# Kernel tuning notes

Hardware: AMD Instinct MI355X
Metric: run time of the kernel (lower is better)

Reference implementation:

```python
import math
import jax, jax.numpy as jnp
from jax import lax

D_MODEL = 1024
BATCH = 8
SEQ = 8192
DEPTH = 2
DEC_BATCH = 32
DEC_SEQ = 16
PAST_LEN = 2048

CHUNK = 64
Q_BLOCK = 128
DA_HEADS = 8
DA_HEAD_DIM = 64
DA_K_ROW = 2 * DA_HEAD_DIM
DA_V_DIM = 2 * DA_HEAD_DIM
ROPE_DIM = DA_HEAD_DIM // 4
ROPE_THETA = 500000.0
GLA_HEADS = 4
GLA_DK = D_MODEL // 2 // GLA_HEADS
GLA_DV = D_MODEL // GLA_HEADS
GLA_RANK = 16
GLA_GATE_NORM = 16.0
D_FF = 2816
CONV_W = 3
EPS = 1e-6
DA_QK = DA_HEADS * 2 * DA_HEAD_DIM
DA_V = DA_HEADS * DA_V_DIM
GLA_QK = GLA_HEADS * GLA_DK
GLA_V = GLA_HEADS * GLA_DV
D_IN = 2 * DA_QK + DA_V + 2 * GLA_QK + 2 * GLA_V + GLA_RANK + 2 * D_MODEL


def _rmsnorm(x, w):
    xf = x.astype(jnp.float32)
    y = xf * lax.rsqrt(jnp.mean(xf * xf, axis=-1, keepdims=True) + EPS)
    return (y * w.astype(jnp.float32)).astype(x.dtype)


def _rope(x, pos):
    half = ROPE_DIM // 2
    inv = ROPE_THETA ** (-jnp.arange(half, dtype=jnp.float32) * 2.0 / ROPE_DIM)
    ang = pos.astype(jnp.float32)[:, None] * inv[None, :]
    cos = jnp.cos(ang)[None, :, None, None, :].astype(x.dtype)
    sin = jnp.sin(ang)[None, :, None, None, :].astype(x.dtype)
    x1 = x[..., :half]
    x2 = x[..., half:ROPE_DIM]
    return jnp.concatenate([x1 * cos - x2 * sin, x2 * cos + x1 * sin, x[..., ROPE_DIM:]], axis=-1)


def _diff_weights(s, lam):
    p = jax.nn.softmax(s, axis=-1)
    return p[:, :, 0] - lam * p[:, :, 1]


def _diff_attn_prompt(q, k, v, lam):
    B, S = q.shape[0], q.shape[1]
    nb = S // Q_BLOCK
    qb = jnp.moveaxis(q.reshape(B, nb, Q_BLOCK, DA_HEADS, 2, DA_HEAD_DIM), 1, 0)
    kpos = jnp.arange(S)
    vf = v.astype(jnp.float32)
    scale = DA_HEAD_DIM ** -0.5

    def block(args):
        qi, bi = args
        s = jnp.einsum('bqhcd,bkhcd->bhcqk', qi, k).astype(jnp.float32) * scale
        qpos = bi * Q_BLOCK + jnp.arange(Q_BLOCK)
        limit = (qpos // CHUNK + 1) * CHUNK
        mask = kpos[None, :] < limit[:, None]
        s = jnp.where(mask, s, -jnp.inf)
        w = _diff_weights(s, lam)
        return jnp.einsum('bhqk,bkhd->bqhd', w, vf)

    o = lax.map(block, (qb, jnp.arange(nb)))
    return jnp.moveaxis(o, 0, 1).reshape(B, S, DA_HEADS, DA_V_DIM)


def _diff_attn_sample(q, k_all, v_all, lam):
    s = jnp.einsum('bqhcd,bkhcd->bhcqk', q, k_all).astype(jnp.float32) * (DA_HEAD_DIM ** -0.5)
    w = _diff_weights(s, lam)
    return jnp.einsum('bhqk,bkhd->bqhd', w, v_all.astype(jnp.float32))


def _gla_chunk(S, inp):
    q, k, v, g = inp
    C = q.shape[2]
    b = jnp.cumsum(g, axis=2)
    o_inter = jnp.einsum('bhtk,bhkv->bhtv', q * jnp.exp(b), S)
    causal = jnp.tril(jnp.ones((C, C), dtype=bool))
    rel = b[:, :, :, None, :] - b[:, :, None, :, :]
    decay = jnp.exp(jnp.where(causal[:, :, None], rel, -jnp.inf))
    A = jnp.sum(q[:, :, :, None, :] * k[:, :, None, :, :] * decay, axis=-1)
    o = o_inter + jnp.einsum('bhts,bhsv->bhtv', A, v)
    b_last = b[:, :, -1:, :]
    S_new = (jnp.exp(b_last[:, :, 0, :])[..., None] * S
             + jnp.einsum('bhsk,bhsv->bhkv', k * jnp.exp(b_last - b), v))
    return S_new, o


def _gla(q, k, v, g, S0):
    B, H, L = q.shape[0], q.shape[1], q.shape[2]
    C = CHUNK if L % CHUNK == 0 else L
    n = L // C

    def split(t):
        return jnp.moveaxis(t.reshape(B, H, n, C, t.shape[-1]), 2, 0)

    S, o = lax.scan(_gla_chunk, S0, (split(q), split(k), split(v), split(g)))
    o = jnp.moveaxis(o, 0, 2).reshape(B, H, L, GLA_DV)
    return o, S


def _layer(x, pos, kv_past, S0, conv_past, li, w_in, w_gk2, b_gk2, lq1, lk1, lq2, lk2,
           da_norm_w, gla_norm_w, w_o, pre_mix_w, post_mix_w, pre_ffn_w, post_ffn_w,
           w_up, conv_w, conv_b, w_down):
    B, L = x.shape[0], x.shape[1]
    f32 = jnp.float32
    xn = _rmsnorm(x, pre_mix_w)
    proj = xn @ w_in
    sizes = (DA_QK, DA_QK, DA_V, GLA_QK, GLA_QK, GLA_V, GLA_V, GLA_RANK, D_MODEL)
    cuts = []
    acc = 0
    for sz in sizes:
        acc += sz
        cuts.append(acc)
    qa, ka, va, qg, kg, vg, rg, lr, ga, gb = jnp.split(proj, cuts, axis=-1)

    qa = _rope(qa.reshape(B, L, DA_HEADS, 2, DA_HEAD_DIM), pos)
    ka = _rope(ka.reshape(B, L, DA_HEADS, 2, DA_HEAD_DIM), pos)
    va = va.reshape(B, L, DA_HEADS, DA_V_DIM)
    lam_init = 0.8 - 0.6 * math.exp(-0.3 * li)
    lam = (jnp.exp(jnp.sum(lq1.astype(f32) * lk1.astype(f32)))
           - jnp.exp(jnp.sum(lq2.astype(f32) * lk2.astype(f32))) + lam_init)
    if kv_past is None:
        oa = _diff_attn_prompt(qa, ka, va, lam)
    else:
        k_past, v_past = kv_past
        P = k_past.shape[1]
        k_all = jnp.concatenate(
            [k_past.reshape(B, P, DA_HEADS, 2, DA_HEAD_DIM).astype(ka.dtype), ka], axis=1)
        v_all = jnp.concatenate([v_past.astype(va.dtype), va], axis=1)
        oa = _diff_attn_sample(qa, k_all, v_all, lam)
    oa = (_rmsnorm(oa, da_norm_w) * (1.0 - lam_init)).reshape(B, L, D_MODEL).astype(x.dtype)
    new_k = ka.reshape(B, L, DA_HEADS, DA_K_ROW)
    new_v = va

    def heads(t, d):
        return t.reshape(B, L, GLA_HEADS, d).transpose(0, 2, 1, 3).astype(f32)

    gk = jax.nn.log_sigmoid((lr @ w_gk2 + b_gk2).astype(f32)) / GLA_GATE_NORM
    og, S_new = _gla(heads(qg, GLA_DK) * (GLA_DK ** -0.5), heads(kg, GLA_DK),
                     heads(vg, GLA_DV), heads(gk, GLA_DK), S0.astype(f32))
    og = og.transpose(0, 2, 1, 3)
    og = _rmsnorm(og, gla_norm_w) * jax.nn.silu(rg.astype(f32)).reshape(B, L, GLA_HEADS, GLA_DV)
    ob = og.reshape(B, L, D_MODEL).astype(x.dtype)

    merged = jax.nn.sigmoid(ga) * oa + jax.nn.sigmoid(gb) * ob
    h = x + _rmsnorm(merged @ w_o, post_mix_w)

    hn = _rmsnorm(h, pre_ffn_w)
    u, g = jnp.split(hn @ w_up, [D_FF], axis=-1)
    gpad = jnp.concatenate([conv_past.astype(g.dtype), g], axis=1)
    gc = conv_b + sum(conv_w[j] * gpad[:, j:j + L] for j in range(CONV_W))
    ffn = (jax.nn.gelu(gc, approximate=True) * u) @ w_down
    out = h + _rmsnorm(ffn, post_ffn_w)
    return out, new_k, new_v, S_new, gpad[:, -(CONV_W - 1):]


def setup_inputs(seed: int = 0) -> dict:
    key = jax.random.key(seed)
    ks = jax.random.split(key, 32)
    nrm = jax.random.normal
    f32 = jnp.float32
    return {
        "x_prompt": nrm(ks[0], (BATCH, SEQ, D_MODEL), f32),
        "x_sample": nrm(ks[1], (DEC_BATCH, DEC_SEQ, D_MODEL), f32),
        "cache_k": nrm(ks[2], (DEPTH, DEC_BATCH, PAST_LEN, DA_HEADS, DA_K_ROW), f32),
        "cache_v": nrm(ks[3], (DEPTH, DEC_BATCH, PAST_LEN, DA_HEADS, DA_V_DIM), f32),
        "state_gla": nrm(ks[4], (DEPTH, DEC_BATCH, GLA_HEADS, GLA_DK, GLA_DV), f32),
        "state_conv": nrm(ks[5], (DEPTH, DEC_BATCH, CONV_W - 1, D_FF), f32),
        "w_in": nrm(ks[6], (DEPTH, D_MODEL, D_IN), f32) * D_MODEL ** -0.5,
        "w_gk2": nrm(ks[7], (DEPTH, GLA_RANK, GLA_QK), f32) * GLA_RANK ** -0.5,
        "b_gk2": nrm(ks[8], (DEPTH, GLA_QK), f32) * 0.1,
        "lambda_q1": nrm(ks[9], (DEPTH, DA_HEAD_DIM), f32) * 0.1,
        "lambda_k1": nrm(ks[10], (DEPTH, DA_HEAD_DIM), f32) * 0.1,
        "lambda_q2": nrm(ks[11], (DEPTH, DA_HEAD_DIM), f32) * 0.1,
        "lambda_k2": nrm(ks[12], (DEPTH, DA_HEAD_DIM), f32) * 0.1,
        "da_norm_w": 1.0 + 0.05 * nrm(ks[13], (DEPTH, DA_V_DIM), f32),
        "gla_norm_w": 1.0 + 0.05 * nrm(ks[14], (DEPTH, GLA_DV), f32),
        "w_o": nrm(ks[15], (DEPTH, D_MODEL, D_MODEL), f32) * D_MODEL ** -0.5,
        "pre_mix_w": 1.0 + 0.05 * nrm(ks[16], (DEPTH, D_MODEL), f32),
        "post_mix_w": 1.0 + 0.05 * nrm(ks[17], (DEPTH, D_MODEL), f32),
        "pre_ffn_w": 1.0 + 0.05 * nrm(ks[18], (DEPTH, D_MODEL), f32),
        "post_ffn_w": 1.0 + 0.05 * nrm(ks[19], (DEPTH, D_MODEL), f32),
        "w_up": nrm(ks[20], (DEPTH, D_MODEL, 2 * D_FF), f32) * D_MODEL ** -0.5,
        "conv_w": nrm(ks[21], (DEPTH, CONV_W, D_FF), f32) * CONV_W ** -0.5,
        "conv_b": nrm(ks[22], (DEPTH, D_FF), f32) * 0.02,
        "w_down": nrm(ks[23], (DEPTH, D_FF, D_MODEL), f32) * D_FF ** -0.5,
    }


def reference(x_prompt, x_sample, cache_k, cache_v, state_gla, state_conv,
              w_in, w_gk2, b_gk2, lambda_q1, lambda_k1, lambda_q2, lambda_k2,
              da_norm_w, gla_norm_w, w_o, pre_mix_w, post_mix_w, pre_ffn_w, post_ffn_w,
              w_up, conv_w, conv_b, w_down):
    B, S = x_prompt.shape[0], x_prompt.shape[1]
    L = x_sample.shape[1]
    P = cache_k.shape[2]
    pos_p = jnp.arange(S)
    pos_s = P + jnp.arange(L)
    hp, hs = x_prompt, x_sample
    kp_l, vp_l, sp_l, cp_l = [], [], [], []
    ks_l, vs_l, ss_l, cs_l = [], [], [], []
    for li in range(DEPTH):
        params = (w_in[li], w_gk2[li], b_gk2[li], lambda_q1[li], lambda_k1[li],
                  lambda_q2[li], lambda_k2[li], da_norm_w[li], gla_norm_w[li], w_o[li],
                  pre_mix_w[li], post_mix_w[li], pre_ffn_w[li], post_ffn_w[li],
                  w_up[li], conv_w[li], conv_b[li], w_down[li])
        S0_p = jnp.zeros((B, GLA_HEADS, GLA_DK, GLA_DV), jnp.float32)
        conv0_p = jnp.zeros((B, CONV_W - 1, D_FF), x_prompt.dtype)
        hp, kp, vp, sp, cp = _layer(hp, pos_p, None, S0_p, conv0_p, li, *params)
        hs, kn, vn, sn, cn = _layer(hs, pos_s, (cache_k[li], cache_v[li]),
                                    state_gla[li], state_conv[li], li, *params)
        kp_l.append(kp); vp_l.append(vp); sp_l.append(sp); cp_l.append(cp)
        ks_l.append(kn); vs_l.append(vn); ss_l.append(sn.astype(state_gla.dtype)); cs_l.append(cn)
    return (hp, hs,
            jnp.stack(kp_l), jnp.stack(vp_l), jnp.stack(sp_l), jnp.stack(cp_l),
            jnp.stack(ks_l), jnp.stack(vs_l), jnp.stack(ss_l), jnp.stack(cs_l))
```

## Files before the change

### kernel.hip

```cpp
#include <hip/hip_runtime.h>
#include <cstdio>
#include <cstdint>
#include <cmath>
__device__ __forceinline__ int opaque_tid() { int t = threadIdx.x; asm volatile("" : "+v"(t)); return t; }
namespace pg8 {
#define PG8_LAS __attribute__((address_space(3)))
typedef unsigned short bf16_t;
typedef short bf16x8 __attribute__((ext_vector_type(8)));
typedef float f32x4 __attribute__((ext_vector_type(4)));
typedef unsigned u32x4 __attribute__((ext_vector_type(4)));
constexpr int BM = 256, BK = 64, HALF = 128, HTB = HALF * BK * 2  , STAGE_BYTES = 8 * HTB, NXCD = 8, WGM = 8;

__host__ __device__ __forceinline__ int lds_byte(int r, int c) { const int st = (r >> 4) * 2 + (c >> 5), rr = r & 15, cc = c & 31, ob = rr * 64 + cc * 2; return st * 1024 + (ob ^ (((ob >> 9) & 1) << 5)); }
__host__ __device__ __forceinline__ void stage_rc(int b, int& R, int& C) { const int st = b / 1024, sb = b % 1024, swz = sb ^ (((sb >> 9) & 1) << 5); R = (st >> 1) * 16 + swz / 64; C = (st & 1) * 32 + (swz % 64) / 2; }
__host__ __device__ __forceinline__ int perm32(int rho) { const int n = rho >> 4, i = rho & 15; return 8 * (i >> 2) + 4 * n + (i & 3); }

struct Unit { int pm, pn; };
struct Gemm { const __attribute__((address_space(1))) bf16_t* A; const __attribute__((address_space(1))) bf16_t* Bt; int M, N, K; };

struct StaticOrder {
    int nM, nN, nwg, G, c;
    __host__ __device__ void init(int M, int N, int G_, int c_) { nM = M / BM; nN = N / BM; nwg = nM * nN; G = G_; c = c_; }
    __host__ __device__ bool next(int i, Unit& u) const {
        const long L = (long)i * G + c; if (L >= nwg) return false;
// ... 462 lines not shown
            if (hi == 0) wsf[r32] = f; \
            LDS_WAIT(); \
            _Pragma("unroll") for (int r = 0; r < 16; ++r) { const float fr_ = wsf[crow(r, hi)]; \
                _Pragma("unroll") for (int d = 0; d < 4; ++d) o[d][r] *= fr_; } } \
        float ls = 0.f; \
        _Pragma("unroll") for (int r = 0; r < 16; ++r) { p0[r] = __builtin_amdgcn_exp2f(p0[r] - mrow); p1[r] = __builtin_amdgcn_exp2f(p1[r] - mrow); ls += p0[r] + p1[r]; } \
        lrow += ls; \
        { u32x4 x; \
          x.x = pk2(p0[0], p0[1]); x.y = pk2(p0[2], p0[3]); x.z = pk2(p0[4], p0[5]); x.w = pk2(p0[6], p0[7]); pw[0] = __builtin_bit_cast(bf16x8, x); \
          x.x = pk2(p0[8], p0[9]); x.y = pk2(p0[10], p0[11]); x.z = pk2(p0[12], p0[13]); x.w = pk2(p0[14], p0[15]); pw[1] = __builtin_bit_cast(bf16x8, x); \
          x.x = pk2(p1[0], p1[1]); x.y = pk2(p1[2], p1[3]); x.z = pk2(p1[4], p1[5]); x.w = pk2(p1[6], p1[7]); pw[2] = __builtin_bit_cast(bf16x8, x); \
          x.x = pk2(p1[8], p1[9]); x.y = pk2(p1[10], p1[11]); x.z = pk2(p1[12], p1[13]); x.w = pk2(p1[14], p1[15]); pw[3] = __builtin_bit_cast(bf16x8, x); } \
    } while (0)
#define ATT_Y(bo) do { const LAS unsigned char* vb_ = lds + (bo) + vfo; \
        _Pragma("unroll") for (int d = 0; d < 4; ++d) { \
            _Pragma("unroll") for (int ks = 0; ks < 4; ++ks) { const s16x4 lo_ = tr16(vb_ + d * 4096 + ks * 1024), hh_ = tr16(vb_ + d * 4096 + ks * 1024 + 512); \
                o[d] = MFMA32(pw[ks], cat8(lo_, hh_), o[d]); } \
            __builtin_amdgcn_sched_barrier(0); } } while (0)
#define ATT_DMA(t, bufo) do { const size_t kr0 = (size_t)b * SEQ + 64 * (t); \
        _Pragma("unroll") for (int i = 0; i < 2; ++i) { const int p = w + 8 * i; \
            glds16(Kb + (kr0 + lane) * 1024 + h * 128 + p * 8, (unsigned)__builtin_amdgcn_readfirstlane((int)(lds0 + (bufo) + p * 1024))); \
            glds16(Vb + (kr0 + 16 * (p & 3) + vrow_l) * 1024 + h * 128 + 32 * (p >> 2) + 8 * vpc, (unsigned)__builtin_amdgcn_readfirstlane((int)(lds0 + (bufo) + 16384 + p * 1024))); } } while (0)
    const unsigned lds0 = (unsigned)(size_t)lds;
    if (MODE == 0) { ATT_DMA(0, 0); VM_WAIT(); } else { ATT_LOAD(0); ATT_STORE(0); }
    __syncthreads();
    const int kfo = (8 * comp + hi) * 1024 + r32 * 16;
    const int vfo = 16384 + ((lane >> 4) & 1) * 32 + (lane & 3) * 8 + (4 * hi + ((lane & 15) >> 2)) * 64;
    int b_prev = 0, b_cur = 0, b_next = 32768;
    const int NI = (MODE == 0) ? NT + 1 : NT;
    for (int i = 0; i < NI; ++i) {
        if (i + 1 < NT) { if (MODE == 0) { ATT_DMA(i + 1, b_next); } else { ATT_LOAD(i + 1); } }
        if (half == 0) { if (i < my_nt) { ATT_X(i, b_cur); ATT_Y(b_cur); } }
        else if (MODE == 0) { if (i >= 1) ATT_Y(b_prev); if (i < NT) ATT_X(i, b_cur); }
        if (MODE == 1 && i + 1 < NT) ATT_STORE(b_next);
        if (MODE == 0) VM_WAIT();
        __syncthreads();
        b_prev = b_cur; b_cur = b_next; b_next = (b_next == 65536) ? 0 : b_next + 32768;
    }
#undef ATT_LOAD
#undef ATT_STORE
#undef ATT_DMA
#undef ATT_X
#undef ATT_Y
    const bool active = (MODE == 0) || (rg == 0);
    if (active) {
        const float lt = sum32x(lrow);
        if (hi == 0) wsf[32 + r32] = lt;
        LDS_WAIT();
#pragma unroll
        for (int r = 0; r < 16; ++r) { const float il = frcp(wsf[32 + crow(r, hi)]);
#pragma unroll
            for (int d = 0; d < 4; ++d) o[d][r] *= il; }
    }
    LAS float* X = (LAS float*)lds;
    if (active && comp == 1) {
#pragma unroll
        for (int d = 0; d < 4; ++d)
#pragma unroll
            for (int r = 0; r < 16; ++r) X[((rg * 4 + d) * 16 + r) * 64 + lane] = o[d][r];
    }
    __syncthreads();
    if (active && comp == 0) {
        float nw[4];
#pragma unroll
        for (int d = 0; d < 4; ++d) nw[d] = normw[32 * d + r32];
#pragma unroll
        for (int r = 0; r < 16; ++r) {
            float ss = 0.f;
#pragma unroll
            for (int d = 0; d < 4; ++d) { const float x = o[d][r] - lam * X[((rg * 4 + d) * 16 + r) * 64 + lane]; o[d][r] = x; ss += x * x; }
            ss = half_sum(ss);
            const float rs = onem * frsq(ss * (1.0f / 128.0f) + EPS);
            const int rr = crow(r, hi);
            if (MODE == 0 || rr < 16) {
                GAS bf16* op = O + (orow0 + rr) * 1024 + h * 128 + r32;
#pragma unroll
                for (int d = 0; d < 4; ++d) op[32 * d] = f2bf(o[d][r] * rs * nw[d]);
            }
        }
    }
    __syncthreads();
}

constexpr int G_QET = 0, G_KET = 24576, G_KDT = 49152, G_VIM = 67584, G_AM = 100352, G_TOT = 109568, G_DV = 113664, G_SSQ = 114176, G_END = 116224;
static_assert(G_END <= RING_BYTES, "gla lds");
struct GlaP { const GAS bf16* QG; const GAS bf16* KG; const GAS bf16* VG; const GAS bf16* GK; const GAS bf16* RG; const GAS bf16* GA; const GAS bf16* GB; const GAS bf16* OA; GAS bf16* MG; const GAS float* gnw; };

template <bool FULL, int MODE>
__device__ __forceinline__ void gla_run(LAS unsigned char* lds, const GlaP& P, size_t m0, int h, int nch, f32x16 (&S)[4], float& dsum0, float& dsum1) {
    const int tid = opaque_tid(), lane = tid & 63, w = __builtin_amdgcn_readfirstlane(tid >> 6), r32 = lane & 31, hi = lane >> 5;
    const int trq = ((lane >> 4) & 1) * 32 + (lane & 3) * 8, q4 = (lane & 15) >> 2;
    unsigned gq[8], qv[8], kv[8]; u32x4 vpre[4];
    unsigned lo_g = (unsigned)((8 * w) * 1024 + 4 * lane), lo_v = (unsigned)((lane >> 2) * 2048 + w * 64 + (lane & 3) * 16);
#define GLA_LOADS(chn) do { const size_t mcn = m0 + (size_t)(chn) * 64; asm volatile("" : "+v"(lo_g), "+v"(lo_v)); \
        const GAS char* gkb = (const GAS char*)(P.GK + mcn * 512 + h * 128); const GAS char* qgb = (const GAS char*)(P.QG + mcn * 512 + h * 128); const GAS char* kgb = (const GAS char*)(P.KG + mcn * 512 + h * 128); \
        const GAS char* vgb = (const GAS char*)(P.VG + mcn * 1024 + h * 256); \
        _Pragma("unroll") for (int i = 0; i < 8; ++i) { const bool valid = (MODE == 0) || (8 * w + i < 16); \
            gq[i] = valid ? *(const GAS unsigned*)(gkb + i * 1024 + lo_g) : 0u; if (FULL) qv[i] = valid ? *(const GAS unsigned*)(qgb + i * 1024 + lo_g) : 0u; kv[i] = valid ? *(const GAS unsigned*)(kgb + i * 1024 + lo_g) : 0u; } \
        _Pragma("unroll") for (int i = 0; i < 4; ++i) { const int s = (lane >> 2) + 16 * i; const bool valid = (MODE == 0) || (s < 16); \
            vpre[i] = valid ? *(const GAS u32x4*)(vgb + i * 32768 + lo_v) : (u32x4){0u, 0u, 0u, 0u}; } } while (0)
    GLA_LOADS(0);
    for (int ch = 0; ch < nch; ++ch) {
        const size_t mc = m0 + (size_t)ch * 64;
        {
            float b0[8], b1[8];
#pragma unroll
            for (int i = 0; i < 8; ++i) { b0[i] = bflo(gq[i]); b1[i] = bfhi(gq[i]); }
#pragma unroll
            for (int i = 1; i < 8; ++i) { b0[i] += b0[i - 1]; b1[i] += b1[i - 1]; }
            LAS float* TOT = (LAS float*)(lds + G_TOT);
            *(LAS f32x2*)(TOT + w * 128 + 2 * lane) = (f32x2){b0[7], b1[7]};
            __syncthreads();
            float p0 = 0.f, p1 = 0.f, t0 = 0.f, t1 = 0.f;
#pragma unroll
            for (int ww = 0; ww < 8; ++ww) { const f32x2 tv = *(const LAS f32x2*)(TOT + ww * 128 + 2 * lane); if (ww < w) { p0 += tv.x; p1 += tv.y; } t0 += tv.x; t1 += tv.y; }
            u32x4 qe0, qe1, ke0, ke1, kd0, kd1;
#pragma unroll
            for (int i = 0; i < 8; i += 2) {
                float v[12];
#pragma unroll
                for (int j = 0; j < 2; ++j) {
                    const float ba = b0[i + j] + p0, bb = b1[i + j] + p1;
                    const float ka = bflo(kv[i + j]), kb_ = bfhi(kv[i + j]);
                    v[8 + j] = ka * __expf(t0 - ba); v[10 + j] = kb_ * __expf(t1 - bb);
                    if (FULL) { const float qa = bflo(qv[i + j]), qb = bfhi(qv[i + j]);
                        v[j] = qa * __expf(ba); v[2 + j] = qb * __expf(bb); v[4 + j] = ka * __expf(-ba); v[6 + j] = kb_ * __expf(-bb); }
                }
                if (FULL) { qe0[i >> 1] = pk2(v[0], v[1]); qe1[i >> 1] = pk2(v[2], v[3]); ke0[i >> 1] = pk2(v[4], v[5]); ke1[i >> 1] = pk2(v[6], v[7]); }
                kd0[i >> 1] = pk2(v[8], v[9]); kd1[i >> 1] = pk2(v[10], v[11]);
            }
            const int c0 = 2 * lane;
            if (FULL) {
                *(LAS u32x4*)(lds + G_QET + c0 * 192 + w * 16) = qe0; *(LAS u32x4*)(lds + G_QET + (c0 + 1) * 192 + w * 16) = qe1;
                *(LAS u32x4*)(lds + G_KET + c0 * 192 + w * 16) = ke0; *(LAS u32x4*)(lds + G_KET + (c0 + 1) * 192 + w * 16) = ke1;
            }
            *(LAS u32x4*)(lds + G_KDT + c0 * 144 + w * 16) = kd0; *(LAS u32x4*)(lds + G_KDT + (c0 + 1) * 144 + w * 16) = kd1;
            if (w == 0) { *(LAS f32x2*)((LAS float*)(lds + G_DV) + c0) = (f32x2){__expf(t0), __expf(t1)}; }
            dsum0 += t0; dsum1 += t1;
#pragma unroll
            for (int i = 0; i < 4; ++i) { const int s = (lane >> 2) + 16 * i; *(LAS u32x4*)(lds + G_VIM + w * 4096 + s * 64 + (lane & 3) * 16) = vpre[i]; }
            if (ch + 1 < nch) GLA_LOADS(ch + 1);
        }
        asm volatile("s_waitcnt lgkmcnt(0)\n\ts_barrier" ::: "memory");
        f32x16 o[2];
        if (FULL) {
            if (w < 3) {
                const int tb = (w + 1) >> 1, sb = w >> 1;
                f32x16 c;
#pragma unroll
                for (int r = 0; r < 16; ++r) c[r] = 0.f;
                const int tro = trq + (8 * hi + q4) * 192;
#pragma unroll
                for (int ks = 0; ks < 8; ++ks) {
                    const LAS unsigned char* ap = lds + G_KET + tro + ks * 16 * 192 + sb * 64; const LAS unsigned char* bp = lds + G_QET + tro + ks * 16 * 192 + tb * 64;
                    c = MFMA32(cat8(tr16(ap), tr16(ap + 4 * 192)), cat8(tr16(bp), tr16(bp + 4 * 192)), c);
                }
                const int t = 32 * tb + r32;
#pragma unroll
                for (int g = 0; g < 4; ++g) { const int s0 = 32 * sb + 8 * g + 4 * hi; float x[4];
#pragma unroll
                    for (int e = 0; e < 4; ++e) x[e] = (s0 + e <= t) ? c[4 * g + e] : 0.f;
                    *(LAS u32x2*)(lds + G_AM + t * 144 + s0 * 2) = (u32x2){pk2(x[0], x[1]), pk2(x[2], x[3])}; }
            } else if (w == 3) {
#pragma unroll
                for (int g = 0; g < 4; ++g) *(LAS u32x2*)(lds + G_AM + r32 * 144 + (32 + 8 * g + 4 * hi) * 2) = (u32x2){0u, 0u};
            }
// ... 100 lines not shown
#pragma unroll
        for (int g4 = 0; g4 < 4; ++g4) {
#pragma unroll
            for (int e = 0; e < 4; ++e) S[kb][4 * g4 + e] = p[off + e * 256];
            off += 8 * 256; asm volatile("" : "+v"(off)); }
}

__device__ __forceinline__ void rowpass(const GAS float* tmp, const GAS float* xin_p, const GAS float* xin_s, GAS float* xout, const GAS float* wpost, const GAS float* wnext, GAS bf16* xn, int gw, int ngw, int lane) {
    for (int m = gw; m < MT; m += ngw) {
        const GAS f32x4* tr = (const GAS f32x4*)(tmp + (size_t)m * DM) + lane;
        const GAS float* xrow = (m < MP) ? xin_p + (size_t)m * DM : xin_s + (size_t)(m - MP) * DM;
        const GAS f32x4* xr = (const GAS f32x4*)xrow + lane;
        f32x4 tv[4], xv[4]; float s = 0.f;
#pragma unroll
        for (int j = 0; j < 4; ++j) { tv[j] = tr[64 * j]; xv[j] = xr[64 * j]; s += (tv[j].x * tv[j].x + tv[j].y * tv[j].y) + (tv[j].z * tv[j].z + tv[j].w * tv[j].w); }
        const float r1 = frsq(wave_sum(s) * (1.f / DM) + EPS);
        float s2 = 0.f;
#pragma unroll
        for (int j = 0; j < 4; ++j) { const f32x4 g = *((const GAS f32x4*)wpost + lane + 64 * j); xv[j] = xv[j] + tv[j] * r1 * g; s2 += (xv[j].x * xv[j].x + xv[j].y * xv[j].y) + (xv[j].z * xv[j].z + xv[j].w * xv[j].w); }
        GAS f32x4* orow = (GAS f32x4*)(xout + (size_t)m * DM) + lane;
#pragma unroll
        for (int j = 0; j < 4; ++j) orow[64 * j] = xv[j];
        if (xn) {
            const float r2 = frsq(wave_sum(s2) * (1.f / DM) + EPS);
            GAS u32x2* o8 = (GAS u32x2*)(xn + (size_t)m * DM) + lane;
#pragma unroll
            for (int j = 0; j < 4; ++j) { const f32x4 g = *((const GAS f32x4*)wnext + lane + 64 * j); u32x2 o; o.x = pk2(xv[j].x * r2 * g.x, xv[j].y * r2 * g.y); o.y = pk2(xv[j].z * r2 * g.z, xv[j].w * r2 * g.w); o8[64 * j] = o; }
        }
    }
}
__device__ __forceinline__ float gelu_tanh(float x) {
    const float u = 0.7978845608028654f * (x + 0.044715f * x * x * x);
    const float e = __expf(2.f * u);
    const float th = 1.f - 2.f * frcp(e + 1.f);
    return 0.5f * x * (1.f + th);
}
__device__ __forceinline__ void act_pass(const GAS bf16* UG, GAS bf16* ACT, const GAS float* convw, const GAS float* convb, const GAS float* sconv  ,
                                         GAS float* cout_p, GAS float* cout_s, int vcu, int G, int tid) {
    if (tid >= DFF / 8) return;
    const int c = tid * 8;
    float w0[8], w1[8], w2[8], cb[8];
#pragma unroll
    for (int e = 0; e < 8; ++e) { w0[e] = convw[c + e]; w1[e] = convw[DFF + c + e]; w2[e] = convw[2 * DFF + c + e]; cb[e] = convb[c + e]; }
    for (int strip = vcu; strip < MT / 16; strip += G) {
        const int m0 = strip * 16; const bool sample = (m0 >= MP);
        float gm2[8], gm1[8];
        if (sample) { const int b = (m0 - MP) >> 4; const GAS float* sc = sconv + (size_t)b * 2 * DFF + c;
#pragma unroll
            for (int e = 0; e < 8; ++e) { gm2[e] = sc[e]; gm1[e] = sc[DFF + e]; } }
        else if ((m0 & (SEQ - 1)) == 0) {
#pragma unroll
            for (int e = 0; e < 8; ++e) { gm2[e] = 0.f; gm1[e] = 0.f; } }
        else { const u32x4 a = *(const GAS u32x4*)(UG + (size_t)(m0 - 2) * 5632 + DFF + c), bq = *(const GAS u32x4*)(UG + (size_t)(m0 - 1) * 5632 + DFF + c);
#pragma unroll
            for (int e = 0; e < 4; ++e) { gm2[2 * e] = bflo(a[e]); gm2[2 * e + 1] = bfhi(a[e]); gm1[2 * e] = bflo(bq[e]); gm1[2 * e + 1] = bfhi(bq[e]); } }
#pragma unroll 4
        for (int i = 0; i < 16; ++i) {
            const size_t m = (size_t)m0 + i;
            const u32x4 uu = *(const GAS u32x4*)(UG + m * 5632 + c), gg = *(const GAS u32x4*)(UG + m * 5632 + DFF + c);
            float g0[8], res[8];
#pragma unroll
            for (int e = 0; e < 4; ++e) { g0[2 * e] = bflo(gg[e]); g0[2 * e + 1] = bfhi(gg[e]); }
#pragma unroll
            for (int e = 0; e < 8; ++e) { const float uv = (e & 1) ? bfhi(uu[e >> 1]) : bflo(uu[e >> 1]);
                const float gc = cb[e] + w0[e] * gm2[e] + w1[e] * gm1[e] + w2[e] * g0[e]; res[e] = gelu_tanh(gc) * uv; gm2[e] = gm1[e]; gm1[e] = g0[e]; }
            u32x4 o; o.x = pk2(res[0], res[1]); o.y = pk2(res[2], res[3]); o.z = pk2(res[4], res[5]); o.w = pk2(res[6], res[7]);
            *(GAS u32x4*)(ACT + m * DFF + c) = o;
        }
        if (sample) { const int b = (m0 - MP) >> 4; GAS float* co = cout_s + (size_t)b * 2 * DFF + c;
#pragma unroll
            for (int e = 0; e < 8; ++e) { co[e] = gm2[e]; co[DFF + e] = gm1[e]; } }
        else if ((m0 & (SEQ - 1)) == SEQ - 16) { const int b = m0 >> 13; GAS float* co = cout_p + (size_t)b * 2 * DFF + c;
#pragma unroll
            for (int e = 0; e < 8; ++e) { co[e] = gm2[e]; co[DFF + e] = gm1[e]; } }
    }
}

__global__ void __launch_bounds__(NWAVES * 64, 2) mega_fwd(Args args) {
#define AIN(i) ((const GAS float*)args.in[i])
    extern __shared__ __attribute__((aligned(16))) unsigned char lds_raw[];
    LAS unsigned char* lds = (LAS unsigned char*)lds_raw;
    volatile LAS unsigned* MISC = (volatile LAS unsigned*)(lds + MISC_OFF);
    const int tid0 = threadIdx.x;
    const int G = gridDim.x; const int bx = blockIdx.x; const int vcu = (G % 8 == 0) ? (bx % 8) * (G / 8) + bx / 8 : bx;
    const int NGW = G * NWAVES;
    GAS unsigned char* ws0 = (GAS unsigned char*)args.ws;
#define OPQ() GAS unsigned char* ws = ws0; GAS float* out = out0; asm volatile("" : "+s"(ws), "+s"(out)); const int tid = opaque_tid(), lane = tid & 63, wave = __builtin_amdgcn_readfirstlane(tid >> 6), gw = vcu * NWAVES + wave; (void)gw; (void)lane
#define GRID_BAR() xcd_barrier_ni(bar.bar, bar.x, bar.st)
    for (int u = tid0; u < (LDS_BYTES - MISC_OFF) / 4; u += NWAVES * 64) ((LAS unsigned*)(lds + MISC_OFF))[u] = 0u;
    __syncthreads();
    XcdBarrier bar = xcd_barrier_post((unsigned*)args.ws + CW_BAR, MISC + 8);
    (void)args.ph_lo;
#ifndef PHMASK
#define PHMASK 0xfffff
#endif
#define IN(k) true
#define EN(i) ((PHMASK >> (i)) & 1)
#ifndef REPMASK
#define REPMASK 0
#endif
#define REP(i) ((REPMASK >> (i)) & 1)
#ifndef NOFOLD
#define NOFOLD 0
#endif
    GAS float* const out0 = (GAS float*)args.out;

    if (EN(0) && IN(0)) { OPQ(); GAS bf16* const XN = (GAS bf16*)(ws + WS_XN);
        LAS float* scr = (LAS float*)(lds + wave * 16384);
        for (int li = 0; li < DEPTH; ++li) {
            GAS unsigned char* wl = ws + WS_W + (size_t)li * W_LAYER;
            const GAS float* w_in = AIN(I_WIN) + (size_t)li * DM * DIN; const GAS float* w_gk2 = AIN(I_WGK2) + (size_t)li * 16 * 512;
            const GAS float* w_o = AIN(I_WO) + (size_t)li * DM * DM; const GAS float* w_up = AIN(I_WUP) + (size_t)li * DM * 2 * DFF; const GAS float* w_dn = AIN(I_WDOWN) + (size_t)li * DFF * DM;
            constexpr int IT_IN = (NIN / 32) * 16, IT_O = 32 * 16, IT_UP = (2 * DFF / 32) * 16, IT_DN = 32 * (DFF / 64);
            for (int it = gw; it < IT_IN + IT_O + IT_UP + IT_DN; it += NGW) {
                int r = it;
                if (r < IT_IN) { const int nb = r >> 4, kb = r & 15;
                    if (nb < 192) transpose_item(w_in, DIN, DM, (GAS bf16*)(wl + W_IN), scr, kb, 32 * nb, 32 * nb, lane, nullptr);
                    else if (nb < 256) transpose_item(w_in, DIN, DM, (GAS bf16*)(wl + W_IN), scr, kb, 32 * nb + 16, 32 * nb, lane, nullptr);
                    else transpose_item(w_in, DIN, DM, (GAS bf16*)(wl + W_IN), scr, kb, 32 * (nb - 256), 32 * nb, lane, w_gk2);
                    continue; }
                r -= IT_IN;
                if (r < IT_O) { transpose_item(w_o, DM, DM, (GAS bf16*)(wl + W_O), scr, r & 15, 32 * (r >> 4), 32 * (r >> 4), lane, nullptr); continue; }
                r -= IT_O;
                if (r < IT_UP) { transpose_item(w_up, 2 * DFF, DM, (GAS bf16*)(wl + W_UP), scr, r & 15, 32 * (r >> 4), 32 * (r >> 4), lane, nullptr); continue; }
                r -= IT_UP;
                { const int nb = r / (DFF / 64), kb = r % (DFF / 64); transpose_item(w_dn, DM, DFF, (GAS bf16*)(wl + W_DN), scr, kb, 32 * nb, 32 * nb, lane, nullptr); }
            }
        }
        for (int i = vcu * 512 + tid; i < SEQ * 8; i += G * 512) { const int pos = i >> 3, f = i & 7; float sn, cs; sincos_acc((float)pos * args.inv_freq[f], sn, cs);
            ((GAS float*)(ws + WS_ROPE))[pos * 16 + f] = cs; ((GAS float*)(ws + WS_ROPE))[pos * 16 + 8 + f] = sn; }
        for (int m = gw; m < MT; m += NGW) { const GAS float* xrow = (m < MP) ? AIN(I_XP) + (size_t)m * DM : AIN(I_XS) + (size_t)(m - MP) * DM;
            rms_row_to_bf16(xrow, AIN(I_PREMIX), XN + (size_t)m * DM, lane); }
        GRID_BAR();
    }

    for (int li = 0; li < DEPTH; ++li) {
        const int pb = 1 + li * 16;
        if (EN(1) && IN(pb + 0)) { OPQ(); GAS unsigned char* wl = ws + WS_W + (size_t)li * W_LAYER; GAS bf16* const XN = (GAS bf16*)(ws + WS_XN); const GAS float* rope = (const GAS float*)(ws + WS_ROPE);
          for (int rep = 0; rep < ((REP(1) && li == 0) ? 2 : 1); ++rep) {
            pg8::Gemm g{(const GAS pg8::bf16_t*)XN, (const GAS pg8::bf16_t*)(wl + W_IN), MT, NIN, DM}; pg8::StaticOrder S; S.init(MT, NIN, G, bx);
            EpiIn E{ws, out + O_KP + (size_t)li * MP * DM, out + O_VP + (size_t)li * MP * DM, out + O_KS + (size_t)li * MS * DM, out + O_VS + (size_t)li * MS * DM, rope, AIN(I_BGK2) + li * 512};
            pg8::gemm_phase<EpiIn, pg8::StaticOrder, true, true>(lds, g, S, E);
            GRID_BAR();
          }
        }
        if (EN(2) && IN(pb + 1)) { OPQ(); GAS unsigned char* wl = ws + WS_W + (size_t)li * W_LAYER; GAS bf16* const XN = (GAS bf16*)(ws + WS_XN); const GAS float* rope = (const GAS float*)(ws + WS_ROPE);
          for (int rep = 0; rep < ((REP(2) && li == 0) ? 2 : 1); ++rep) {
            float lam, onem;
            { const float a = wave_sum(AIN(I_LQ1)[li * 64 + lane] * AIN(I_LK1)[li * 64 + lane]), c = wave_sum(AIN(I_LQ2)[li * 64 + lane] * AIN(I_LK2)[li * 64 + lane]);
              const float lam_init = 0.8f - 0.6f * expf(-0.3f * (float)li); lam = expf(a) - expf(c) + lam_init; onem = 1.0f - lam_init; }
            const GAS bf16* QA = (const GAS bf16*)(ws + WS_QA); const GAS bf16* KA = (const GAS bf16*)(ws + WS_KA); const GAS bf16* VA = (const GAS bf16*)(ws + WS_VA);
            const GAS float* nw = AIN(I_DANW) + li * 128;
            for (int rp = 0; rp < ((REP(10) && li == 0) ? 2 : 1); ++rp)
            if (EN(10)) for (int un = vcu; un < DB * 8; un += G)
                attn_unit<1>(lds, QA, KA, VA, (GAS bf16*)(ws + WS_OA), AIN(I_CK) + (size_t)li * DB * PAST * DM, AIN(I_CV) + (size_t)li * DB * PAST * DM, un >> 3, un & 7, 0, lam, onem, nw);
            for (int rp = 0; rp < ((REP(11) && li == 0) ? 2 : 1); ++rp)
            if (EN(11)) for (int it = vcu; it < 256; it += G) {
                GlaP P{(const GAS bf16*)(ws + WS_QG), (const GAS bf16*)(ws + WS_KG), (const GAS bf16*)(ws + WS_VG), (const GAS bf16*)(ws + WS_GK), nullptr, nullptr, nullptr, nullptr, nullptr, nullptr};
                f32x16 S[4];
#pragma unroll
                for (int kb = 0; kb < 4; ++kb)
#pragma unroll
                    for (int r = 0; r < 16; ++r) S[kb][r] = 0.f;
                float ds0 = 0.f, ds1 = 0.f;
                const int bh = it >> 3, grp = it & 7;
                gla_run<false, 0>(lds, P, (size_t)(bh >> 2) * SEQ + grp * 1024, bh & 3, 16, S, ds0, ds1);
                gla_store_state((GAS float*)(ws + WS_SLOC) + (size_t)it * 32768, S, wave, lane & 31, lane >> 5);
                if (wave == 0) { GAS float* dg = (GAS float*)(ws + WS_DG) + it * 128 + 2 * lane; dg[0] = __expf(ds0); dg[1] = __expf(ds1); }
            }
            if (EN(12)) for (int pi = vcu; pi < 2048; pi += G) {
                const int bh = (pi % 256) >> 2, s = (pi & 3) + 4 * (pi / 256);
                attn_unit<0>(lds, QA, KA, VA, (GAS bf16*)(ws + WS_OA), nullptr, nullptr, bh >> 3, bh & 7, 63 - s, lam, onem, nw);
                attn_unit<0>(lds, QA, KA, VA, (GAS bf16*)(ws + WS_OA), nullptr, nullptr, bh >> 3, bh & 7, s, lam, onem, nw);
            }
            GRID_BAR();
          }
        }
        if (EN(3) && IN(pb + 2)) { OPQ(); GAS unsigned char* wl = ws + WS_W + (size_t)li * W_LAYER; GAS bf16* const XN = (GAS bf16*)(ws + WS_XN); const GAS float* rope = (const GAS float*)(ws + WS_ROPE);
          for (int rep = 0; rep < ((REP(3) && li == 0) ? 2 : 1); ++rep) {
            GlaP P{(const GAS bf16*)(ws + WS_QG), (const GAS bf16*)(ws + WS_KG), (const GAS bf16*)(ws + WS_VG), (const GAS bf16*)(ws + WS_GK), (const GAS bf16*)(ws + WS_RG), (const GAS bf16*)(ws + WS_GA), (const GAS bf16*)(ws + WS_GB),
                   (const GAS bf16*)(ws + WS_OA), (GAS bf16*)(ws + WS_QA), AIN(I_GLANW) + li * 256};
            const int r32 = lane & 31, hh = lane >> 5;
            if (EN(13)) for (int it = vcu; it < 256; it += G) {
                const int bh = it >> 3, grp = it & 7;
                f32x16 S[4];
#pragma unroll
                for (int kb = 0; kb < 4; ++kb)
#pragma unroll
                    for (int r = 0; r < 16; ++r) S[kb][r] = 0.f;
                for (int j = 0; j < (NOFOLD ? 0 : grp); ++j) {
                    const GAS float* dg = (const GAS float*)(ws + WS_DG) + (size_t)(bh * 8 + j) * 128 + 4 * hh; const GAS float* sl = (const GAS float*)(ws + WS_SLOC) + (size_t)(bh * 8 + j) * 32768;
                    unsigned off = (unsigned)(4 * hh * 256 + 32 * wave + r32);
#pragma unroll
                    for (int kb = 0; kb < 4; ++kb)
#pragma unroll
                        for (int g4 = 0; g4 < 4; ++g4) { const f32x4 d4 = *(const GAS f32x4*)(dg + 32 * kb + 8 * g4);
#pragma unroll
                            for (int e = 0; e < 4; ++e) S[kb][4 * g4 + e] = S[kb][4 * g4 + e] * d4[e] + sl[off + e * 256];
                            off += 8 * 256; asm volatile("" : "+v"(off)); }
                }
                float ds0 = 0.f, ds1 = 0.f;
                gla_run<true, 0>(lds, P, (size_t)(bh >> 2) * SEQ + grp * 1024, bh & 3, 16, S, ds0, ds1);
                if (grp == 7) gla_store_state(out + O_GP + ((size_t)li * 32 + bh) * 32768, S, wave, r32, hh);
            }
            if (EN(14)) for (int it = vcu; it < DB * 4; it += G) {
                const int b = it >> 2, h = it & 3;
                const GAS float* s0 = AIN(I_SG) + ((size_t)li * DB * 4 + it) * 32768;
                f32x16 S[4];
                gla_load_state(s0, S, wave, r32, hh);
                float ds0 = 0.f, ds1 = 0.f;
                gla_run<true, 1>(lds, P, (size_t)MP + b * 16, h, 1, S, ds0, ds1);
                gla_store_state(out + O_GS + ((size_t)li * DB * 4 + it) * 32768, S, wave, r32, hh);
            }
            GRID_BAR();
          }
        }
        if (EN(4) && IN(pb + 3)) { OPQ(); GAS unsigned char* wl = ws + WS_W + (size_t)li * W_LAYER; GAS bf16* const XN = (GAS bf16*)(ws + WS_XN); const GAS float* rope = (const GAS float*)(ws + WS_ROPE);
          for (int rep = 0; rep < ((REP(4) && li == 0) ? 2 : 1); ++rep) {
            pg8::Gemm g{(const GAS pg8::bf16_t*)(ws + WS_QA), (const GAS pg8::bf16_t*)(wl + W_O), MT, DM, DM}; pg8::StaticOrder S; S.init(MT, DM, G, bx);
            EpiF32 E{(GAS float*)(ws + WS_TMP), DM};
            pg8::gemm_phase<EpiF32, pg8::StaticOrder, true, true>(lds, g, S, E);
            GRID_BAR();
          }
        }
        if (EN(5) && IN(pb + 4)) { OPQ(); GAS unsigned char* wl = ws + WS_W + (size_t)li * W_LAYER; GAS bf16* const XN = (GAS bf16*)(ws + WS_XN); const GAS float* rope = (const GAS float*)(ws + WS_ROPE);
          for (int rep = 0; rep < ((REP(5) && li == 0) ? 2 : 1); ++rep) {
            rowpass((const GAS float*)(ws + WS_TMP), li == 0 ? AIN(I_XP) : out, li == 0 ? AIN(I_XS) : out + (size_t)MP * DM, out,
                    AIN(I_POSTMIX) + li * DM, AIN(I_PREFFN) + li * DM, XN, gw, NGW, lane);
            GRID_BAR();
          }
        }
        if (EN(6) && IN(pb + 5)) { OPQ(); GAS unsigned char* wl = ws + WS_W + (size_t)li * W_LAYER; GAS bf16* const XN = (GAS bf16*)(ws + WS_XN); const GAS float* rope = (const GAS float*)(ws + WS_ROPE);
          for (int rep = 0; rep < ((REP(6) && li == 0) ? 2 : 1); ++rep) {
            pg8::Gemm g{(const GAS pg8::bf16_t*)XN, (const GAS pg8::bf16_t*)(wl + W_UP), MT, 2 * DFF, DM}; pg8::StaticOrder S; S.init(MT, 2 * DFF, G, bx);
            EpiB16 E{(GAS bf16*)(ws + WS_UG), 2 * DFF};
            pg8::gemm_phase<EpiB16, pg8::StaticOrder, true, true>(lds, g, S, E);
            GRID_BAR();
          }
        }
        if (EN(7) && IN(pb + 6)) { OPQ(); GAS unsigned char* wl = ws + WS_W + (size_t)li * W_LAYER; GAS bf16* const XN = (GAS bf16*)(ws + WS_XN); const GAS float* rope = (const GAS float*)(ws + WS_ROPE);
          for (int rep = 0; rep < ((REP(7) && li == 0) ? 2 : 1); ++rep) {
            act_pass((const GAS bf16*)(ws + WS_UG), (GAS bf16*)(ws + WS_ACT), AIN(I_CONVW) + (size_t)li * 3 * DFF, AIN(I_CONVB) + (size_t)li * DFF, AIN(I_SC) + (size_t)li * DB * 2 * DFF,
                     out + O_CP + (size_t)li * NB * 2 * DFF, out + O_CS + (size_t)li * DB * 2 * DFF, vcu, G, tid);
            GRID_BAR();
          }
        }
        if (EN(8) && IN(pb + 7)) { OPQ(); GAS unsigned char* wl = ws + WS_W + (size_t)li * W_LAYER; GAS bf16* const XN = (GAS bf16*)(ws + WS_XN); const GAS float* rope = (const GAS float*)(ws + WS_ROPE);
          for (int rep = 0; rep < ((REP(8) && li == 0) ? 2 : 1); ++rep) {
            pg8::Gemm g{(const GAS pg8::bf16_t*)(ws + WS_ACT), (const GAS pg8::bf16_t*)(wl + W_DN), MT, DM, DFF}; pg8::StaticOrder S; S.init(MT, DM, G, bx);
            EpiF32 E{(GAS float*)(ws + WS_TMP), DM};
            pg8::gemm_phase<EpiF32, pg8::StaticOrder, true, true>(lds, g, S, E);
            GRID_BAR();
          }
        }
        if (EN(9) && IN(pb + 8)) { OPQ(); GAS unsigned char* wl = ws + WS_W + (size_t)li * W_LAYER; GAS bf16* const XN = (GAS bf16*)(ws + WS_XN); const GAS float* rope = (const GAS float*)(ws + WS_ROPE);
            const bool more = (li + 1 < DEPTH);
// ... 28 lines not shown
```

Before: 12.96 ms.

## Add software-pipelined prompt attention unit with async LDS DMA and lazy rescale

Replaces the generic prompt attention unit with a dedicated kernel path. It streams K/V tiles into a four-slot LDS ring via direct global-to-LDS loads. It interleaves the QK MFMAs of one tile with the PV MFMAs and exp2 of the previous tile. It also skips the output rescale unless the running max grows by more than a threshold. The aim is to hide memory latency and softmax ALU work behind matrix ops, at the cost of higher register pressure and more complex, fragile scheduling. Grid index variables are also made opaque per phase.

```diff
diff --git a/kernel.hip b/kernel.hip
--- a/kernel.hip
+++ b/kernel.hip
@@ -568,6 +568,138 @@
     __syncthreads();
 }
 
+constexpr int ATT_WSF = 131072 + 1024;
+#define ASBAR() __builtin_amdgcn_sched_barrier(0)
+#define APIN(x) asm volatile("" : "+v"(x))
+__device__ __forceinline__ float max3f(float a, float b, float c) { float r; asm("v_max3_f32 %0, %1, %2, %3" : "=v"(r) : "v"(a), "v"(b), "v"(c)); return r; }
+__device__ __forceinline__ void attn_prompt_unit(LAS unsigned char* lds, const GAS bf16* Q, const GAS bf16* Kb, const GAS bf16* Vb, GAS bf16* O,
+                                                 int b, int h, int qblk, float lam, float onem, const GAS float* normw) {
+    const int tid = opaque_tid(), lane = tid & 63, w = __builtin_amdgcn_readfirstlane(tid >> 6), r32 = lane & 31, hi = lane >> 5;
+    const int comp = w & 1, rg = w >> 1, half = w >> 2;
+    const int NT = 2 * qblk + 2, my_nt = NT - 1 + half;
+    const size_t orow0 = (size_t)b * SEQ + qblk * 128 + rg * 32;
+    bf16x8 qr[4];
+    { const GAS bf16* qp = Q + (orow0 + r32) * 1024 + h * 128 + comp * 64 + hi * 8;
+#pragma unroll
+      for (int s = 0; s < 4; ++s) qr[s] = *(const GAS bf16x8*)(qp + 16 * s); }
+    asm volatile("" : "+v"(qr[0]), "+v"(qr[1]), "+v"(qr[2]), "+v"(qr[3]));
+    LAS float* wsf = (LAS float*)(lds + ATT_WSF) + w * 64;
+    f32x16 o[4];
+#pragma unroll
+    for (int d = 0; d < 4; ++d)
+#pragma unroll
+        for (int r = 0; r < 16; ++r) o[d][r] = 0.f;
+    float mrow = 0.f, lrow = 0.f;
+    f32x16 pA0, pA1, pB0, pB1;
+    const f32x16 zero16 = {0.f, 0.f, 0.f, 0.f, 0.f, 0.f, 0.f, 0.f, 0.f, 0.f, 0.f, 0.f, 0.f, 0.f, 0.f, 0.f};
+    const unsigned lds0 = (unsigned)(size_t)lds;
+    const int vrow_l = lane >> 2, vpc = lane & 3;
+    const int kfo = (8 * comp + hi) * 1024 + r32 * 16;
+    const int vfo = 16384 + ((lane >> 4) & 1) * 32 + (lane & 3) * 8 + (4 * hi + ((lane & 15) >> 2)) * 64;
+    const GAS bf16* kg = Kb + ((size_t)b * SEQ + lane) * 1024 + h * 128 + w * 8;
+    const GAS bf16* vg = Vb + ((size_t)b * SEQ + 16 * (w & 3) + vrow_l) * 1024 + h * 128 + 32 * (w >> 2) + 8 * vpc;
+#define PA_DMA(t) do { const int so_ = ((t) & 3) * 32768; const size_t to_ = (size_t)(t) * 65536; \
+        glds16(kg + to_, (unsigned)__builtin_amdgcn_readfirstlane((int)(lds0 + so_ + w * 1024))); \
+        glds16(kg + to_ + 64, (unsigned)__builtin_amdgcn_readfirstlane((int)(lds0 + so_ + (w + 8) * 1024))); \
+        glds16(vg + to_, (unsigned)__builtin_amdgcn_readfirstlane((int)(lds0 + so_ + 16384 + w * 1024))); \
+        glds16(vg + to_ + 64, (unsigned)__builtin_amdgcn_readfirstlane((int)(lds0 + so_ + 16384 + (w + 8) * 1024))); } while (0)
+#define PA_KF(so, j) (*(const LAS bf16x8*)(lds + (so) + kfo + ((j) >> 1) * 2048 + ((j) & 1) * 512))
+#define PA_VF(so, g) cat8(tr16(lds + (so) + vfo + ((g) >> 2) * 4096 + ((g) & 3) * 1024), tr16(lds + (so) + vfo + ((g) >> 2) * 4096 + ((g) & 3) * 1024 + 512))
+#define PA_SEL(P0, P1, e) (((e) < 16) ? P0[(e) & 15] : P1[(e) & 15])
+#define PA_WAITBAR(n) asm volatile("s_waitcnt vmcnt(" #n ") lgkmcnt(0)\n\ts_barrier" ::: "memory")
+#define PA_STEP(C0, C1, P0, P1, kso, vso, MASKED) do { \
+        bf16x8 kf_[8]; bf16x8 vf_[16]; u32x4 pk_[4]; bool resc_ = false; \
+        kf_[0] = PA_KF(kso, 0); kf_[1] = PA_KF(kso, 1); ASBAR(); \
+        float sacc_ = P0[0] + P0[1]; \
+        _Pragma("unroll") for (int j = 0; j < 8; ++j) { \
+            if (j + 2 < 8) kf_[j + 2] = PA_KF(kso, j + 2); else vf_[j - 6] = PA_VF(vso, j - 6); \
+            if (j == 0) C0 = MFMA32(kf_[j], qr[0], zero16); else if (j == 1) C1 = MFMA32(kf_[j], qr[0], zero16); \
+            else if (j & 1) C1 = MFMA32(kf_[j], qr[j >> 1], C1); else C0 = MFMA32(kf_[j], qr[j >> 1], C0); \
+            sacc_ += PA_SEL(P0, P1, 2 + 4 * j); sacc_ += PA_SEL(P0, P1, 3 + 4 * j); \
+            if (j < 7) { sacc_ += PA_SEL(P0, P1, 4 + 4 * j); sacc_ += PA_SEL(P0, P1, 5 + 4 * j); } \
+            APIN(sacc_); \
+            pk_[j >> 1][(j & 1) * 2] = pk2(PA_SEL(P0, P1, 4 * j), PA_SEL(P0, P1, 4 * j + 1)); pk_[j >> 1][(j & 1) * 2 + 1] = pk2(PA_SEL(P0, P1, 4 * j + 2), PA_SEL(P0, P1, 4 * j + 3)); \
+            APIN(pk_[j >> 1]); ASBAR(); } \
+        lrow += sacc_; \
+        if (MASKED) { _Pragma("unroll") for (int r = 0; r < 16; ++r) { C0[r] = -1.0e30f; C1[r] = -1.0e30f; } } \
+        { float a_ = max3f(C0[0], C0[1], C1[0]), b_ = max3f(C0[2], C0[3], C1[1]); a_ = max3f(a_, C1[2], C1[3]); \
+          _Pragma("unroll") for (int r = 4; r < 16; r += 4) { a_ = max3f(a_, C0[r], C0[r + 1]); b_ = max3f(b_, C0[r + 2], C0[r + 3]); a_ = max3f(a_, C1[r], C1[r + 1]); b_ = max3f(b_, C1[r + 2], C1[r + 3]); } \
+          const float mx_ = max32x(fmaxf(a_, b_)); \
+          if (__builtin_expect(__any(mx_ > mrow + 8.f), 0)) { const float mn_ = fmaxf(mrow, mx_); const float f_ = __builtin_amdgcn_exp2f(mrow - mn_); lrow *= f_; mrow = mn_; if (hi == 0) wsf[r32] = f_; resc_ = true; } } \
+        ASBAR(); \
+        _Pragma("unroll") for (int g = 0; g < 16; ++g) { \
+            if (g + 2 < 16) vf_[g + 2] = PA_VF(vso, g + 2); \
+            o[g >> 2] = MFMA32(__builtin_bit_cast(bf16x8, pk_[g & 3]), vf_[g], o[g >> 2]); \
+            if (g < 8) { C0[2 * g] = __builtin_amdgcn_exp2f(C0[2 * g] - mrow); C0[2 * g + 1] = __builtin_amdgcn_exp2f(C0[2 * g + 1] - mrow); APIN(C0); } \
+            else { C1[2 * g - 16] = __builtin_amdgcn_exp2f(C1[2 * g - 16] - mrow); C1[2 * g - 15] = __builtin_amdgcn_exp2f(C1[2 * g - 15] - mrow); APIN(C1); } \
+            ASBAR(); } \
+        if (resc_) { LDS_WAIT(); \
+            _Pragma("unroll") for (int r = 0; r < 16; ++r) { const float fr_ = wsf[crow(r, hi)]; \
+                _Pragma("unroll") for (int d = 0; d < 4; ++d) o[d][r] *= fr_; } } \
+    } while (0)
+#define PA_DRAIN(P0, P1, vso) do { float sacc_ = 0.f; \
+        _Pragma("unroll") for (int r = 0; r < 16; ++r) sacc_ += P0[r] + P1[r]; \
+        lrow += sacc_; u32x4 pk_[4]; \
+        _Pragma("unroll") for (int k = 0; k < 4; ++k) { pk_[k][0] = pk2(PA_SEL(P0, P1, 8 * k), PA_SEL(P0, P1, 8 * k + 1)); pk_[k][1] = pk2(PA_SEL(P0, P1, 8 * k + 2), PA_SEL(P0, P1, 8 * k + 3)); \
+            pk_[k][2] = pk2(PA_SEL(P0, P1, 8 * k + 4), PA_SEL(P0, P1, 8 * k + 5)); pk_[k][3] = pk2(PA_SEL(P0, P1, 8 * k + 6), PA_SEL(P0, P1, 8 * k + 7)); } \
+        _Pragma("unroll") for (int g = 0; g < 16; ++g) o[g >> 2] = MFMA32(__builtin_bit_cast(bf16x8, pk_[g & 3]), PA_VF(vso, g), o[g >> 2]); } while (0)
+#pragma unroll
+    for (int r = 0; r < 16; ++r) { pB0[r] = 0.f; pB1[r] = 0.f; }
+    mrow = -1.0e30f;
+    PA_DMA(0); PA_DMA(1); PA_WAITBAR(4);
+    for (int i = 0; i < NT; i += 2) {
+        if (i + 2 < NT) PA_DMA(i + 2);
+        PA_STEP(pA0, pA1, pB0, pB1, (i & 3) * 32768, ((i == 0 ? 0 : i - 1) & 3) * 32768, false);
+        if (i + 2 < NT) PA_WAITBAR(4); else PA_WAITBAR(0);
+        if (i + 3 < NT) PA_DMA(i + 3);
+        PA_STEP(pB0, pB1, pA0, pA1, ((i + 1) & 3) * 32768, (i & 3) * 32768, (half == 0 && i + 2 == NT));
+        if (i + 3 < NT) PA_WAITBAR(4); else PA_WAITBAR(0);
+    }
+    PA_DRAIN(pB0, pB1, ((NT - 1) & 3) * 32768);
+    __syncthreads();
+#undef PA_DMA
+#undef PA_KF
+#undef PA_VF
+#undef PA_SEL
+#undef PA_WAITBAR
+#undef PA_STEP
+#undef PA_DRAIN
+    {
+        const float lt = sum32x(lrow);
+        if (hi == 0) wsf[32 + r32] = lt;
+        LDS_WAIT();
+#pragma unroll
+        for (int r = 0; r < 16; ++r) { const float il = frcp(wsf[32 + crow(r, hi)]);
+#pragma unroll
+            for (int d = 0; d < 4; ++d) o[d][r] *= il; }
+    }
+    LAS float* X = (LAS float*)lds;
+    if (comp == 1) {
+#pragma unroll
+        for (int d = 0; d < 4; ++d)
+#pragma unroll
+            for (int r = 0; r < 16; ++r) X[((rg * 4 + d) * 16 + r) * 64 + lane] = o[d][r];
+    }
+    __syncthreads();
+    if (comp == 0) {
+        float nw[4];
+#pragma unroll
+        for (int d = 0; d < 4; ++d) nw[d] = normw[32 * d + r32];
+#pragma unroll
+        for (int r = 0; r < 16; ++r) {
+            float ss = 0.f;
+#pragma unroll
+            for (int d = 0; d < 4; ++d) { const float x = o[d][r] - lam * X[((rg * 4 + d) * 16 + r) * 64 + lane]; o[d][r] = x; ss += x * x; }
+            ss = half_sum(ss);
+            const float rs = onem * frsq(ss * (1.0f / 128.0f) + EPS);
+            GAS bf16* op = O + (orow0 + crow(r, hi)) * 1024 + h * 128 + r32;
+#pragma unroll
+            for (int d = 0; d < 4; ++d) op[32 * d] = f2bf(o[d][r] * rs * nw[d]);
+        }
+    }
+    __syncthreads();
+}
+
 constexpr int G_QET = 0, G_KET = 24576, G_KDT = 49152, G_VIM = 67584, G_AM = 100352, G_TOT = 109568, G_DV = 113664, G_SSQ = 114176, G_END = 116224;
 static_assert(G_END <= RING_BYTES, "gla lds");
 struct GlaP { const GAS bf16* QG; const GAS bf16* KG; const GAS bf16* VG; const GAS bf16* GK; const GAS bf16* RG; const GAS bf16* GA; const GAS bf16* GB; const GAS bf16* OA; GAS bf16* MG; const GAS float* gnw; };
@@ -834,10 +966,9 @@
     LAS unsigned char* lds = (LAS unsigned char*)lds_raw;
     volatile LAS unsigned* MISC = (volatile LAS unsigned*)(lds + MISC_OFF);
     const int tid0 = threadIdx.x;
-    const int G = gridDim.x; const int bx = blockIdx.x; const int vcu = (G % 8 == 0) ? (bx % 8) * (G / 8) + bx / 8 : bx;
-    const int NGW = G * NWAVES;
+    const int G0 = gridDim.x; const int bx0 = blockIdx.x; const int vcu0 = (G0 % 8 == 0) ? (bx0 % 8) * (G0 / 8) + bx0 / 8 : bx0;
     GAS unsigned char* ws0 = (GAS unsigned char*)args.ws;
-#define OPQ() GAS unsigned char* ws = ws0; GAS float* out = out0; asm volatile("" : "+s"(ws), "+s"(out)); const int tid = opaque_tid(), lane = tid & 63, wave = __builtin_amdgcn_readfirstlane(tid >> 6), gw = vcu * NWAVES + wave; (void)gw; (void)lane
+#define OPQ() GAS unsigned char* ws = ws0; GAS float* out = out0; asm volatile("" : "+s"(ws), "+s"(out)); int G = G0, bx = bx0, vcu = vcu0; asm volatile("" : "+s"(G), "+s"(bx), "+s"(vcu)); const int NGW = G * NWAVES; (void)NGW; (void)bx; const int tid = opaque_tid(), lane = tid & 63, wave = __builtin_amdgcn_readfirstlane(tid >> 6), gw = vcu * NWAVES + wave; (void)gw; (void)lane
 #define GRID_BAR() xcd_barrier_ni(bar.bar, bar.x, bar.st)
     for (int u = tid0; u < (LDS_BYTES - MISC_OFF) / 4; u += NWAVES * 64) ((LAS unsigned*)(lds + MISC_OFF))[u] = 0u;
     __syncthreads();
@@ -922,8 +1053,8 @@
             }
             if (EN(12)) for (int pi = vcu; pi < 2048; pi += G) {
                 const int bh = (pi % 256) >> 2, s = (pi & 3) + 4 * (pi / 256);
-                attn_unit<0>(lds, QA, KA, VA, (GAS bf16*)(ws + WS_OA), nullptr, nullptr, bh >> 3, bh & 7, 63 - s, lam, onem, nw);
-                attn_unit<0>(lds, QA, KA, VA, (GAS bf16*)(ws + WS_OA), nullptr, nullptr, bh >> 3, bh & 7, s, lam, onem, nw);
+                attn_prompt_unit(lds, QA, KA, VA, (GAS bf16*)(ws + WS_OA), bh >> 3, bh & 7, 63 - s, lam, onem, nw);
+                attn_prompt_unit(lds, QA, KA, VA, (GAS bf16*)(ws + WS_OA), bh >> 3, bh & 7, s, lam, onem, nw);
             }
             GRID_BAR();
           }
```

Result: faster. 11.52 ms (-11.2%).
